# Performance work log

Measured on AMD Instinct MI355X. Metric: run time of the kernel, lower is better.

The kernel has to match this reference:

```python
import math
import jax
import jax.numpy as jnp
from jax import lax

D_MODEL = 2048
BATCH = 8
SEQ = 2048
DEPTH = 2

GRID_W = 64
CTX_LEN = 256
HEAD_DIM = 128
N_MIXERS = 4
GROUP_HEADS = D_MODEL // HEAD_DIM // N_MIXERS
GROUP_WIDTH = GROUP_HEADS * HEAD_DIM
MIX_WIDTH = N_MIXERS * GROUP_WIDTH
GQA_HEADS = GROUP_HEADS
GQA_KV_HEADS = GROUP_HEADS // 2
NA_HEADS = GROUP_HEADS
WIN_ROWS = 8
WIN_COLS = 16
DIFF_HEADS = GROUP_HEADS
DIFF_QK_DIM = HEAD_DIM // 2
SWA_HEADS = GROUP_HEADS
SWA_KV_HEADS = GROUP_HEADS // 2
WINDOW = 128
Q_BLOCK = 128
MLP_HIDDEN = 4 * D_MODEL
N_MOD = 6
ROPE_THETA = 10000.0
NORM_EPS = 1e-6
NEG_INF = -1e30
PROJ_HEADS = (GQA_HEADS, GQA_KV_HEADS, GQA_KV_HEADS, NA_HEADS, NA_HEADS, NA_HEADS, 2 * DIFF_HEADS, 2 * DIFF_HEADS, DIFF_HEADS, SWA_HEADS, SWA_KV_HEADS, SWA_KV_HEADS)
PROJ_DIMS = (HEAD_DIM, HEAD_DIM, HEAD_DIM, HEAD_DIM, HEAD_DIM, HEAD_DIM, DIFF_QK_DIM, DIFF_QK_DIM, HEAD_DIM, HEAD_DIM, HEAD_DIM, HEAD_DIM)
PROJ_WIDTH = sum(h * d for h, d in zip(PROJ_HEADS, PROJ_DIMS))


def rms_norm(x, g):
    xf = x.astype(jnp.float32)
    y = xf * lax.rsqrt(jnp.mean(xf * xf, axis=-1, keepdims=True) + NORM_EPS)
    return (y * g.astype(jnp.float32)).astype(x.dtype)


def modulate(h, shift, scale):
    return h * (1 + scale) + shift


def axial_rope(n_tok, dim):
    t = jnp.arange(n_tok)
    row = (t // GRID_W).astype(jnp.float32)
    col = (t % GRID_W).astype(jnp.float32)
    n_freq = dim // 4
    inv_freq = ROPE_THETA ** (-jnp.arange(n_freq, dtype=jnp.float32) / n_freq)
    ang = jnp.concatenate([row[:, None] * inv_freq, col[:, None] * inv_freq], axis=-1)
    return jnp.cos(ang), jnp.sin(ang)


def apply_rope(x, cos, sin):
    xf = x.astype(jnp.float32).reshape(*x.shape[:-1], -1, 2)
    x0, x1 = xf[..., 0], xf[..., 1]
    c = cos[None, :, None, :]
    s = sin[None, :, None, :]
    return jnp.stack([x0 * c - x1 * s, x0 * s + x1 * c], axis=-1).reshape(x.shape).astype(x.dtype)


def split_heads(p):
    parts, start = [], 0
    for h, d in zip(PROJ_HEADS, PROJ_DIMS):
        parts.append(p[..., start:start + h * d].reshape(*p.shape[:-1], h, d))
        start += h * d
    return parts


def to_blocks(a, size):
    b, s = a.shape[:2]
    return jnp.swapaxes(a.reshape(b, s // size, size, *a.shape[2:]), 0, 1)


def from_blocks(a):
    nb, b, size = a.shape[:3]
    return jnp.swapaxes(a, 0, 1).reshape(b, nb * size, *a.shape[3:])


def gqa_attend(q, k, v, bias=None, sink=None):
    b, nq, h, d = q.shape
    hkv = k.shape[2]
    g = h // hkv
    qg = q.reshape(b, nq, hkv, g, d)
    s = jnp.einsum('bqhgd,bkhd->bhgqk', qg, k).astype(jnp.float32) * (d ** -0.5)
    if bias is not None:
        s = s + bias
    if sink is not None:
        sk = jnp.broadcast_to(sink.astype(jnp.float32).reshape(1, hkv, g, 1, 1), s.shape[:-1] + (1,))
        p = jax.nn.softmax(jnp.concatenate([s, sk], axis=-1), axis=-1)[..., :-1]
    else:
        p = jax.nn.softmax(s, axis=-1)
    o = jnp.einsum('bhgqk,bkhd->bqhgd', p.astype(v.dtype), v)
    return o.reshape(b, nq, h * v.shape[-1])


def mixer_global_gqa(q, k, v, qc, kc, vc, gq, gk, cos, sin, with_ctx):
    q = apply_rope(rms_norm(q, gq), cos, sin)
    k = apply_rope(rms_norm(k, gk), cos, sin)
    kc = rms_norm(kc, gk)
    k_all = jnp.concatenate([k, kc], axis=1)
    v_all = jnp.concatenate([v, vc], axis=1)
    out = from_blocks(lax.map(lambda qb: gqa_attend(qb, k_all, v_all), to_blocks(q, Q_BLOCK)))
    out_c = gqa_attend(rms_norm(qc, gq), kc, vc) if with_ctx else None
    return out, out_c


def mixer_neighbourhood(q, k, v, qc, kc, vc, rpb, with_ctx):
    b, s, h, d = q.shape
    rows = s // GRID_W
    wr = min(WIN_ROWS, rows)
    wc = min(WIN_COLS, GRID_W)
    n_nb = wr * wc
    scale = d ** -0.5
    k_grid = k.reshape(b, rows, GRID_W, h, d)
    v_grid = v.reshape(b, rows, GRID_W, h, d)
    col = jnp.arange(GRID_W)
    col_idx = jnp.clip(col - wc // 2, 0, GRID_W - wc)[:, None] + jnp.arange(wc)[None, :]
    dcol = col_idx - col[:, None] + WIN_COLS - 1

    def row_block(args):
        r, qr = args
        r_start = jnp.clip(r - wr // 2, 0, rows - wr)
        kr = lax.dynamic_slice_in_dim(k_grid, r_start, wr, axis=1)[:, :, col_idx]
        vr = lax.dynamic_slice_in_dim(v_grid, r_start, wr, axis=1)[:, :, col_idx]
        drow = r_start + jnp.arange(wr) - r + WIN_ROWS - 1
        bias = rpb[:, drow[None, :, None], dcol[:, None, :]].astype(jnp.float32)
        s_nb = jnp.einsum('bqhd,biqjhd->bhqij', qr, kr).astype(jnp.float32) * scale + bias[None]
        s_cx = jnp.einsum('bqhd,bkhd->bhqk', qr, kc).astype(jnp.float32) * scale
        p = jax.nn.softmax(jnp.concatenate([s_nb.reshape(b, h, GRID_W, n_nb), s_cx], axis=-1), axis=-1).astype(v.dtype)
        o = (jnp.einsum('bhqij,biqjhd->bqhd', p[..., :n_nb].reshape(b, h, GRID_W, wr, wc), vr)
             + jnp.einsum('bhqk,bkhd->bqhd', p[..., n_nb:], vc))
        return o.reshape(b, GRID_W, h * d)

    out = from_blocks(lax.map(row_block, (jnp.arange(rows), to_blocks(q, GRID_W))))
    out_c = gqa_attend(qc, kc, vc) if with_ctx else None
    return out, out_c


def diff_attend(q, k, v, lam):
    s = jnp.einsum('bqhd,bkhd->bhqk', q, k).astype(jnp.float32) * (q.shape[-1] ** -0.5)
    a = jax.nn.softmax(s, axis=-1)
    p = (a[:, 0::2] - lam * a[:, 1::2]).astype(v.dtype)
    return jnp.einsum('bhqk,bkhd->bqhd', p, v)


def mixer_diff(q, k, v, qc, kc, vc, lq1, lk1, lq2, lk2, gsub, lam_init, cos, sin, with_ctx):
    f32 = jnp.float32
    lam = (jnp.exp(jnp.sum(lq1.astype(f32) * lk1.astype(f32)))
           - jnp.exp(jnp.sum(lq2.astype(f32) * lk2.astype(f32))) + lam_init)
    q = apply_rope(q, cos, sin)
    k = apply_rope(k, cos, sin)
    k_all = jnp.concatenate([k, kc], axis=1)
    v_all = jnp.concatenate([v, vc], axis=1)

    def post(o):
        return (rms_norm(o, gsub) * (1 - lam_init)).reshape(o.shape[0], o.shape[1], -1)

    out = from_blocks(lax.map(lambda qb: post(diff_attend(qb, k_all, v_all, lam)), to_blocks(q, Q_BLOCK)))
    out_c = post(diff_attend(qc, kc, vc, lam)) if with_ctx else None
    return out, out_c


def mixer_window_gqa(q, k, v, qc, kc, vc, sink, cos, sin, with_ctx):
    b, s = q.shape[:2]
    span = Q_BLOCK + 2 * WINDOW
    q = apply_rope(q, cos, sin)
    k = apply_rope(k, cos, sin)
    pad = ((0, 0), (WINDOW, WINDOW), (0, 0), (0, 0))
    k_pad = jnp.pad(k, pad)
    v_pad = jnp.pad(v, pad)
    ctx_bias = jnp.zeros((Q_BLOCK, kc.shape[1]), jnp.float32)

    def block(args):
        i, qb = args
        start = i * Q_BLOCK
        kb = lax.dynamic_slice_in_dim(k_pad, start, span, axis=1)
        vb = lax.dynamic_slice_in_dim(v_pad, start, span, axis=1)
        q_pos = start + jnp.arange(Q_BLOCK)
        k_pos = start - WINDOW + jnp.arange(span)
        valid = (k_pos[None, :] >= 0) & (k_pos[None, :] < s) & (jnp.abs(q_pos[:, None] - k_pos[None, :]) <= WINDOW)
        bias = jnp.concatenate([jnp.where(valid, 0.0, NEG_INF), ctx_bias], axis=-1)
        return gqa_attend(qb, jnp.concatenate([kb, kc], axis=1), jnp.concatenate([vb, vc], axis=1), bias=bias, sink=sink)

    out = from_blocks(lax.map(block, (jnp.arange(s // Q_BLOCK), to_blocks(q, Q_BLOCK))))
    out_c = gqa_attend(qc, kc, vc, sink=sink) if with_ctx else None
    return out, out_c


def squared_relu_mlp(h, w_up, w_down):
    return jnp.square(jax.nn.relu(h @ w_up)) @ w_down


def setup_inputs(seed: int = 0) -> dict:
    key = jax.random.key(seed)
    ks = iter(jax.random.split(key, 24))

    def nrm(shape, scale=1.0):
        return jax.random.normal(next(ks), shape, jnp.float32) * scale

    def gain(shape):
        return 1.0 + 0.1 * nrm(shape)

    L = DEPTH
    return {
        'x': nrm((BATCH, SEQ, D_MODEL)),
        'c': nrm((BATCH, D_MODEL)),
        'ctx': nrm((BATCH, CTX_LEN, D_MODEL)),
        'c_ctx': nrm((D_MODEL,)),
        'g_mix': gain((L, D_MODEL)),
        'g_mlp': gain((L, D_MODEL)),
        'w_mod': nrm((L, D_MODEL, N_MOD * D_MODEL), 0.5 * D_MODEL ** -0.5),
        'b_mod': nrm((L, N_MOD * D_MODEL), 0.02),
        'w_in': nrm((L, D_MODEL, PROJ_WIDTH), D_MODEL ** -0.5),
        'w_out': nrm((L, MIX_WIDTH, D_MODEL), MIX_WIDTH ** -0.5),
        'gqa_gq': gain((L, HEAD_DIM)),
        'gqa_gk': gain((L, HEAD_DIM)),
        'na_rpb': nrm((L, NA_HEADS, 2 * WIN_ROWS - 1, 2 * WIN_COLS - 1), 0.1),
        'diff_lq1': nrm((L, DIFF_QK_DIM), 0.1),
        'diff_lk1': nrm((L, DIFF_QK_DIM), 0.1),
        'diff_lq2': nrm((L, DIFF_QK_DIM), 0.1),
        'diff_lk2': nrm((L, DIFF_QK_DIM), 0.1),
        'diff_gsub': gain((L, HEAD_DIM)),
        'swa_sink': nrm((L, SWA_HEADS), 0.5),
        'w_up': nrm((L, D_MODEL, MLP_HIDDEN), D_MODEL ** -0.5),
        'w_down': nrm((L, MLP_HIDDEN, D_MODEL), MLP_HIDDEN ** -0.5),
        'g_final': gain((D_MODEL,)),
    }


def reference(x, c, ctx, c_ctx, g_mix, g_mlp, w_mod, b_mod, w_in, w_out, gqa_gq, gqa_gk, na_rpb,
              diff_lq1, diff_lk1, diff_lq2, diff_lk2, diff_gsub, swa_sink, w_up, w_down, g_final):
    b, s, _ = x.shape
    cos_h, sin_h = axial_rope(s, HEAD_DIM)
    cos_d, sin_d = axial_rope(s, DIFF_QK_DIM)
    cond_x = jax.nn.silu(c)
    cond_c = jax.nn.silu(c_ctx)
    for l in range(DEPTH):
        with_ctx = l < DEPTH - 1
        mod_x = (cond_x @ w_mod[l] + b_mod[l]).reshape(b, N_MOD, 1, D_MODEL)
        mod_c = (cond_c @ w_mod[l] + b_mod[l]).reshape(N_MOD, 1, D_MODEL)
        hx = modulate(rms_norm(x, g_mix[l]), mod_x[:, 0], mod_x[:, 1])
        hc = modulate(rms_norm(ctx, g_mix[l]), mod_c[0], mod_c[1])
        (aq, ak, av, bq, bk, bv, cq, ck, cv, dq, dk, dv) = split_heads(hx @ w_in[l])
        (aqc, akc, avc, bqc, bkc, bvc, cqc, ckc, cvc, dqc, dkc, dvc) = split_heads(hc @ w_in[l])
        oa, oa_c = mixer_global_gqa(aq, ak, av, aqc, akc, avc, gqa_gq[l], gqa_gk[l], cos_h, sin_h, with_ctx)
        ob, ob_c = mixer_neighbourhood(bq, bk, bv, bqc, bkc, bvc, na_rpb[l], with_ctx)
        oc, oc_c = mixer_diff(cq, ck, cv, cqc, ckc, cvc, diff_lq1[l], diff_lk1[l], diff_lq2[l], diff_lk2[l],
                              diff_gsub[l], 0.8 - 0.6 * math.exp(-0.3 * l), cos_d, sin_d, with_ctx)
        od, od_c = mixer_window_gqa(dq, dk, dv, dqc, dkc, dvc, swa_sink[l], cos_h, sin_h, with_ctx)
        x = x + mod_x[:, 2] * (jnp.concatenate([oa, ob, oc, od], axis=-1) @ w_out[l])
        x = x + mod_x[:, 5] * squared_relu_mlp(modulate(rms_norm(x, g_mlp[l]), mod_x[:, 3], mod_x[:, 4]), w_up[l], w_down[l])
        if with_ctx:
            ctx = ctx + mod_c[2] * (jnp.concatenate([oa_c, ob_c, oc_c, od_c], axis=-1) @ w_out[l])
            ctx = ctx + mod_c[5] * squared_relu_mlp(modulate(rms_norm(ctx, g_mlp[l]), mod_c[3], mod_c[4]), w_up[l], w_down[l])
    return rms_norm(x, g_final)
```

## Files before the change

### kernel.hip

```cpp
#include <hip/hip_runtime.h>
#include <hip/hip_cooperative_groups.h>
#include <cstdio>
#include <cstdint>
namespace cg = cooperative_groups;

constexpr int DM = 2048, NB = 8, SEQ = 2048, CTXL = 256, PW = 5120, HID = 8192, HIDP = HID + 64  , NMOD = 6, MODW = NMOD * DM;
constexpr int MX = NB * SEQ, MC = NB * CTXL, MT = MX + MC;
constexpr float NORM_EPS = 1e-6f;
constexpr int NWAVES = 8, NTHREADS = 512;
constexpr int LDS_BYTES = 147456;
constexpr size_t WIN_B = (size_t)PW * DM * 2, WOUT_B = (size_t)DM * DM * 2, WUP_B = (size_t)HID * DM * 2, WDN_B = (size_t)DM * HIDP * 2, WL_B = WIN_B + WOUT_B + WUP_B + WDN_B;
constexpr size_t WS_WT = 1u << 20;
constexpr size_t WS_MOD = WS_WT + 2 * WL_B;
constexpr size_t MOD_B = (size_t)2 * 9 * MODW * 4;
constexpr size_t WS_ROPE = WS_MOD + MOD_B;
constexpr size_t ROPE_B = (size_t)2048 * 64 * 4 * 2 + (size_t)2048 * 32 * 4 * 2;
constexpr size_t WS_X = WS_ROPE + ROPE_B;
constexpr size_t X_B = (size_t)MT * DM * 4;
constexpr size_t WS_H0 = WS_X + X_B;
constexpr size_t H0_B = (size_t)MT * DM * 2;
constexpr size_t WS_BIG = WS_H0 + H0_B;
constexpr size_t BIG_B = (size_t)MT * HIDP * 2;
constexpr size_t WS_P = WS_BIG, P_B = (size_t)MT * PW * 2;
constexpr size_t WS_AO = WS_P + P_B, AO_B = (size_t)MT * DM * 2;
static_assert(WS_AO + AO_B <= WS_BIG + BIG_B, "overlay");
constexpr size_t WS_STASH = WS_BIG + BIG_B, STASH_B = (size_t)256 * 2 * 256 * 128 * 4;
constexpr size_t WS_END = WS_STASH + STASH_B;
static_assert(WS_MOD % 256 == 0 && WS_ROPE % 256 == 0 && WS_X % 256 == 0 && WS_H0 % 256 == 0 && WS_BIG % 256 == 0 && WS_AO % 256 == 0 && WS_STASH % 256 == 0, "align");

typedef unsigned short bf16;
#define LAS __attribute__((address_space(3)))
__device__ __forceinline__ float bf2f(unsigned v) { return __builtin_bit_cast(float, v << 16); }
__device__ __forceinline__ unsigned f2bf(float f) { unsigned u = __builtin_bit_cast(unsigned, f); return (u + 0x7fffu + ((u >> 16) & 1u)) >> 16; }
__device__ __forceinline__ unsigned pk2(float lo, float hi) { return f2bf(lo) | (f2bf(hi) << 16); }
template <int K> __device__ __forceinline__ float sum_xor(float v) {
    if constexpr (K < 32) return v + __builtin_bit_cast(float, __builtin_amdgcn_ds_swizzle(__builtin_bit_cast(int, v), (K << 10) | 0x1f));
    else { const unsigned b = __builtin_bit_cast(unsigned, v); auto rr = __builtin_amdgcn_permlane32_swap(b, b, false, false); return __builtin_bit_cast(float, (unsigned)rr[0]) + __builtin_bit_cast(float, (unsigned)rr[1]); }
}
__device__ __forceinline__ float wave_sum(float v) {
    v = sum_xor<1>(v); v = sum_xor<2>(v); v = sum_xor<4>(v); v = sum_xor<8>(v); v = sum_xor<16>(v); v = sum_xor<32>(v);
    return v;
}
#define MK_COOP 1
#define RES_SP2 false
#define XB_TMO      128
#define XB_XCNT(j)  (256  + 64 * (j))
#define XB_XSUB(j)  (1280 + 64 * (j))
#define XB_XGEN(j)  (2304 + 64 * (j))
#define XB_TOP      3328
#define XB_TOPGEN   3392
#define XCD_BAR_WORDS 3456
#define XB_SPIN_CAP (1u << 18)

__device__ __forceinline__ unsigned xb_ld(unsigned* p)              { return __hip_atomic_load(p, __ATOMIC_RELAXED, __HIP_MEMORY_SCOPE_AGENT); }
__device__ __forceinline__ unsigned xb_add(unsigned* p, unsigned v) { return __hip_atomic_fetch_add(p, v, __ATOMIC_RELAXED, __HIP_MEMORY_SCOPE_AGENT); }
__device__ __forceinline__ unsigned xb_xcc_id() { return (unsigned)__builtin_amdgcn_s_getreg((3 << 11) | 20) & 0xFu; }
#define XB_SPIN(cond, bar) do { unsigned _sp = 0; while (cond) { __builtin_amdgcn_s_sleep(1); \
    if ((++_sp & 255u) == 0u) { if (xb_ld(&(bar)[XB_TMO])) break; if (_sp > XB_SPIN_CAP) { atomicAdd(&(bar)[XB_TMO], 1u); break; } } } } while (0)

struct XcdBarrier {
    unsigned* bar; unsigned x;
    volatile LAS unsigned* st;
};

__device__ __forceinline__ XcdBarrier xcd_barrier_post(unsigned* bar, volatile LAS unsigned* st) {
    XcdBarrier b; b.bar = bar; b.x = xb_xcc_id(); b.st = st;
    if (threadIdx.x == 0) (void)xb_add(&bar[XB_XCNT(b.x)], 1u);
// ... 51 lines not shown

__host__ __device__ __forceinline__ int lds_byte(int r, int c) { const int st = (r >> 4) * 2 + (c >> 5), rr = r & 15, cc = c & 31, ob = rr * 64 + cc * 2; return st * 1024 + (ob ^ (((ob >> 9) & 1) << 5)); }
__host__ __device__ __forceinline__ void stage_rc(int b, int& R, int& C) { const int st = b / 1024, sb = b % 1024, swz = sb ^ (((sb >> 9) & 1) << 5); R = (st >> 1) * 16 + swz / 64; C = (st & 1) * 32 + (swz % 64) / 2; }
__host__ __device__ __forceinline__ int perm32(int rho) { const int n = rho >> 4, i = rho & 15; return 8 * (i >> 2) + 4 * n + (i & 3); }

struct Unit { int pm, pn, ks; };
struct Gemm { const bf16_t* A; const bf16_t* Bt; int M, N, K, Kext; };

struct StaticOrder {
    int nM, nN, nwg, G, c, wgm;
    __host__ __device__ void init(int M, int N, int G_, int c_, int wgm_ = WGM) { nM = M / BM; nN = N / BM; nwg = nM * nN; G = G_; c = c_; wgm = wgm_; }
    __host__ __device__ bool next(int i, Unit& u) const {
        const long L = (long)i * G + c; if (L >= nwg) return false;
        int wgid = (int)L; { const int q = nwg / NXCD, r = nwg % NXCD, xcd = wgid % NXCD, off = wgid / NXCD; wgid = (xcd < r ? xcd * (q + 1) : r * (q + 1) + (xcd - r) * q) + off; }
        const int nig = wgm * nN, gid = wgid / nig, fm = gid * wgm, gsz = (nM - fm) < wgm ? (nM - fm) : wgm;
        u.pm = fm + ((wgid % nig) % gsz); u.pn = (wgid % nig) / gsz; u.ks = 0; return true;
    }
    __device__ __forceinline__ void a_ready(const Unit&) const {}
    __device__ __forceinline__ void done(const Unit&) const {}
};

__device__ __forceinline__ unsigned cvt_pk_bf16(float lo, float hi) { unsigned r; asm volatile("v_cvt_pk_bf16_f32 %0, %1, %2" : "=v"(r) : "v"(lo), "v"(hi)); return r; }
typedef float f32x2 __attribute__((ext_vector_type(2)));
template <int ACT> struct EpiStore {
    static constexpr bool PERM = true, AFTER_DRAIN = false;
    bf16_t* O; int ldc;
    __device__ __forceinline__ void operator()(const f32x4 (&acc)[2][2][4][2], const Unit& u, int wr, int wc, int fr, int fq) const {
        const int row0 = u.pm * BM + wr * 64 + fr; const int col0 = u.pn * BM + wc * 32 + 8 * fq;
#pragma unroll
        for (int ai = 0; ai < 2; ++ai)
#pragma unroll
            for (int m = 0; m < 4; ++m) { bf16_t* rowp = O + (size_t)(row0 + ai * HALF + m * 16) * ldc + col0;
#pragma unroll
                for (int bj = 0; bj < 2; ++bj) { f32x4 v0 = acc[ai][bj][m][0], v1 = acc[ai][bj][m][1];
                    if (ACT == 1) {
#pragma unroll
                        for (int e = 0; e < 4; ++e) { float a = fmaxf(v0[e], 0.f), b = fmaxf(v1[e], 0.f); v0[e] = a * a; v1[e] = b * b; } }
                    u32x4 w; w.x = cvt_pk_bf16(v0[0], v0[1]); w.y = cvt_pk_bf16(v0[2], v0[3]); w.z = cvt_pk_bf16(v1[0], v1[1]); w.w = cvt_pk_bf16(v1[2], v1[3]);
                    *(u32x4*)(rowp + bj * HALF) = w; } }
    }
};
struct EpiResid {
    static constexpr bool PERM = false, AFTER_DRAIN = false;
    const float* resX; const float* resC; float* out; const float* gate; bf16_t* xb;
    __device__ __forceinline__ void operator()(const f32x4 (&acc)[2][2][4][2], const Unit& u, int wr, int wc, int fr, int fq) const {
        const int batch = u.pm < 64 ? (u.pm >> 3) : 8;
        const float* res = u.pm < 64 ? resX + (size_t)u.pm * BM * 2048 : resC + (size_t)(u.pm - 64) * BM * 2048;
        float* o = out + (size_t)u.pm * BM * 2048;
        const int col0 = u.pn * BM + wc * 32 + 4 * fq;
        const float* gp = gate + (size_t)batch * 12288 + col0;
        f32x4 gv[2][2];
#pragma unroll
        for (int bj = 0; bj < 2; ++bj)
#pragma unroll
            for (int n = 0; n < 2; ++n) gv[bj][n] = *(const f32x4*)(gp + bj * HALF + n * 16);
#pragma unroll
        for (int ai = 0; ai < 2; ++ai)
#pragma unroll
          for (int mh = 0; mh < 2; ++mh) {
            f32x4 rv[2][2][2];
#pragma unroll
            for (int mm = 0; mm < 2; ++mm) { const int m = mh * 2 + mm; const size_t off = (size_t)(ai * HALF + wr * 64 + m * 16 + fr) * 2048 + col0;
#pragma unroll
                for (int bj = 0; bj < 2; ++bj)
#pragma unroll
                    for (int n = 0; n < 2; ++n) rv[mm][bj][n] = *(const f32x4*)(res + off + bj * HALF + n * 16); }
            __builtin_amdgcn_sched_barrier(0);
#pragma unroll
            for (int mm = 0; mm < 2; ++mm) { const int m = mh * 2 + mm; const size_t off = (size_t)(ai * HALF + wr * 64 + m * 16 + fr) * 2048 + col0;
#pragma unroll
                for (int bj = 0; bj < 2; ++bj)
#pragma unroll
                    for (int n = 0; n < 2; ++n) { const f32x4 y = rv[mm][bj][n] + gv[bj][n] * acc[ai][bj][m][n]; *(f32x4*)(o + off + bj * HALF + n * 16) = y;
                        if (xb) { typedef unsigned u32x2 __attribute__((ext_vector_type(2))); u32x2 w; w.x = cvt_pk_bf16(y[0], y[1]); w.y = cvt_pk_bf16(y[2], y[3]); *(u32x2*)(xb + (size_t)u.pm * BM * 2048 + off + bj * HALF + n * 16) = w; } } }
            __builtin_amdgcn_sched_barrier(0);
          }
    }
};

struct EpiPart {
    static constexpr bool PERM = false, AFTER_DRAIN = false;
    float* part; int pm0; size_t slice;
    __device__ __forceinline__ void operator()(const f32x4 (&acc)[2][2][4][2], const Unit& u, int wr, int wc, int fr, int fq) const {
        float* o = part + (size_t)u.ks * slice + (size_t)(u.pm - pm0) * BM * 2048;
        const int col0 = u.pn * BM + wc * 32 + 4 * fq;
#pragma unroll
        for (int ai = 0; ai < 2; ++ai)
#pragma unroll
            for (int m = 0; m < 4; ++m) { const size_t off = (size_t)(ai * HALF + wr * 64 + m * 16 + fr) * 2048 + col0;
#pragma unroll
                for (int bj = 0; bj < 2; ++bj)
#pragma unroll
                    for (int n = 0; n < 2; ++n) *(f32x4*)(o + off + bj * HALF + n * 16) = acc[ai][bj][m][n]; }
    }
};
struct SplitOrder {
    int pm0, nM, nN, NS, G, c;
    __host__ __device__ void init(int pm0_, int nM_, int nN_, int NS_, int G_, int c_) { pm0 = pm0_; nM = nM_; nN = nN_; NS = NS_; G = G_; c = c_; }
    __host__ __device__ bool next(int i, Unit& u) const {
        const long L = (long)i * G + c; if (L >= (long)nM * nN * NS) return false;
        const int t = (int)L / NS; u.ks = (int)L % NS; u.pm = pm0 + t % nM; u.pn = t / nM; return true;
    }
    __device__ __forceinline__ void a_ready(const Unit&) const {}
    __device__ __forceinline__ void done(const Unit&) const {}
};

struct EpiInProj {
    static constexpr bool PERM = true, AFTER_DRAIN = false;
    bf16_t* O; int ldc; const float* gq; const float* gk; const float* rope; PG8_LAS float* red;
    __device__ __forceinline__ void operator()(const f32x4 (&acc)[2][2][4][2], const Unit& u, int wr, int wc, int fr, int fq) const {
        const int pn = u.pn; const bool lat = u.pm < 64;
        const int kind = pn <= 2 ? 1 : ((pn >= 10 && pn <= 13) ? 2 : ((pn >= 16 && pn <= 18) ? 3 : 0));
        const int row0 = u.pm * BM + wr * 64 + fr; const int col0 = pn * BM + wc * 32 + 8 * fq;
        const bool do_rope = lat && kind != 0;
        f32x4 g0 = (f32x4){1.f, 1.f, 1.f, 1.f}, g1 = g0;
        if (kind == 1) {
// ... 11 lines not shown
        }
        const float* cosT = rope; const float* sinT = rope + 2048 * 64; int tw = 64, p0 = wc * 16 + 4 * fq;
        if (kind == 2) { cosT = rope + 2 * 2048 * 64; sinT = cosT + 2048 * 32; tw = 32; p0 = (wc & 1) * 16 + 4 * fq; }
        f32x4 csa[2][4], sna[2][4];
#pragma unroll
        for (int ai = 0; ai < 2; ++ai)
#pragma unroll
            for (int m = 0; m < 4; ++m) { csa[ai][m] = (f32x4){1.f, 1.f, 1.f, 1.f}; sna[ai][m] = (f32x4){0.f, 0.f, 0.f, 0.f};
                if (do_rope) { const int pos = (row0 + ai * HALF + m * 16) & 2047; csa[ai][m] = *(const f32x4*)(cosT + pos * tw + p0); sna[ai][m] = *(const f32x4*)(sinT + pos * tw + p0); } }
        __builtin_amdgcn_sched_barrier(0);
#pragma unroll
        for (int ai = 0; ai < 2; ++ai)
#pragma unroll
            for (int m = 0; m < 4; ++m) { const int row = row0 + ai * HALF + m * 16; bf16_t* rowp = O + ((size_t)(pn * 2) * ldc + row) * 128 + wc * 32 + 8 * fq;
                const f32x4 cs = csa[ai][m], sn = sna[ai][m];
#pragma unroll
                for (int bj = 0; bj < 2; ++bj) { f32x4 v0 = acc[ai][bj][m][0], v1 = acc[ai][bj][m][1];
                    if (kind == 1) { const f32x4 t = *(const PG8_LAS f32x4*)(red + ((ai * HALF + wr * 64 + m * 16 + fr) * 2 + bj) * 4);
                        const float r = 1.0f / sqrtf(((t[0] + t[1]) + (t[2] + t[3])) * (1.0f / 128.0f) + 1e-6f); v0 = v0 * r * g0; v1 = v1 * r * g1; }
                    if (kind != 0) { const f32x4 a = v0, b = v1;
                        v0[0] = a[0] * cs[0] - a[1] * sn[0]; v0[1] = a[0] * sn[0] + a[1] * cs[0]; v0[2] = a[2] * cs[1] - a[3] * sn[1]; v0[3] = a[2] * sn[1] + a[3] * cs[1];
                        v1[0] = b[0] * cs[2] - b[1] * sn[2]; v1[1] = b[0] * sn[2] + b[1] * cs[2]; v1[2] = b[2] * cs[3] - b[3] * sn[3]; v1[3] = b[2] * sn[3] + b[3] * cs[3]; }
                    u32x4 w; w.x = cvt_pk_bf16(v0[0], v0[1]); w.y = cvt_pk_bf16(v0[2], v0[3]); w.z = cvt_pk_bf16(v1[0], v1[1]); w.w = cvt_pk_bf16(v1[2], v1[3]);
                    *(u32x4*)(rowp + (size_t)bj * ldc * 128) = w; } }
    }
};
template <class Epi, class Sched, bool ALIGN_EPI = false, bool SP2 = false>
__device__ __forceinline__ void gemm_phase(PG8_LAS unsigned char* lds, const Gemm g, const Sched& S, const Epi& E) {
    int tid_ = threadIdx.x; asm volatile("" : "+v"(tid_));
    const int tid = tid_, wid = __builtin_amdgcn_readfirstlane(tid >> 6), lane = tid & 63, wr = wid >> 2, wc = wid & 3, fr = lane & 15, fq = lane >> 4;
    const int K = g.K, nt = g.Kext / BK; const size_t sstep = (size_t)g.Kext * 2;
    unsigned voffA[2], voffB[2];
#pragma unroll
    for (int i = 0; i < 2; ++i) { int R, C; stage_rc(tid * 16 + i * 8192, R, C); const int Rb = Epi::PERM ? ((R & ~31) + perm32(R & 31)) : R;
        voffA[i] = (unsigned)(R * K + C) * 2u; voffB[i] = (unsigned)(Rb * K + C) * 2u; }
    const size_t kstep = (size_t)(BK * 2);
    const size_t hstep = (size_t)HALF * K * 2;
    const size_t tstep = 2 * hstep;
    const unsigned ldsw = (unsigned)wid * 1024u;
    const int aoff = lds_byte(wr * 64 + fr, fq * 8), boff = lds_byte(wc * 32 + fr, fq * 8);
#define PG8_SA(b, h) (((b) * 2 + (h)) * HTB)
#define PG8_SB(b, h) ((4 + (b) * 2 + (h)) * HTB)
#define PG8_STAGE(bufoff, gbase, voff) do { _Pragma("unroll") for (int _i = 0; _i < 2; ++_i) \
        __builtin_amdgcn_global_load_lds((const unsigned*)((const char*)(gbase) + (voff)[_i]), (PG8_LAS unsigned*)(lds + (bufoff) + ldsw + _i * 8192), 16, 0, 0); } while (0)
#define PG8_LDA(dst, b, h) do { _Pragma("unroll") for (int m = 0; m < 4; ++m) _Pragma("unroll") for (int k = 0; k < 2; ++k) dst[m][k] = *(const PG8_LAS bf16x8*)(lds + PG8_SA(b, h) + aoff + m * 2048 + k * 1024); } while (0)
#define PG8_LDB(dst, b, h) do { _Pragma("unroll") for (int n = 0; n < 2; ++n) _Pragma("unroll") for (int k = 0; k < 2; ++k) dst[n][k] = *(const PG8_LAS bf16x8*)(lds + PG8_SB(b, h) + boff + n * 2048 + k * 1024); } while (0)
#define PG8_MMA(ai, bj, At, Bt) do { __builtin_amdgcn_s_setprio(1); _Pragma("unroll") for (int m = 0; m < 4; ++m) _Pragma("unroll") for (int n = 0; n < 2; ++n) _Pragma("unroll") for (int k = 0; k < 2; ++k) \
// ... 446 lines not shown
                for (int i = 0; i < 4; ++i)
#pragma unroll
                    for (int j = 0; j < 4; ++j) acc[r][j] += cv[i] * w[i][j]; }
        }
#pragma unroll
        for (int r = 0; r < 9; ++r)
#pragma unroll
            for (int j = 0; j < 4; ++j) { float v = acc[r][j]; v = sum_xor<8>(v); v = sum_xor<16>(v); v = sum_xor<32>(v); if (lane < 8) part[(wave * 9 + r) * 32 + c4 * 4 + j] = v; }
        __syncthreads();
        if (tid < 288) { const int r = tid >> 5, n = tid & 31; float s = 0.f;
#pragma unroll
            for (int w = 0; w < 8; ++w) s += part[(w * 9 + r) * 32 + n];
            MOD[(size_t)(l * 9 + r) * MODW + n0 + n] = s + a.in[I_BMOD][l * MODW + n0 + n]; }
        __syncthreads();
    }
    weight_transposes(a, lds_, 0, vcu, G); weight_transposes(a, lds_, 1, vcu, G);
    float* cosH = (float*)(a.ws + WS_ROPE); float* sinH = cosH + 2048 * 64; float* cosD = sinH + 2048 * 64; float* sinD = cosD + 2048 * 32;
    for (int i = blockIdx.x * NTHREADS + tid; i < 2048 * 96; i += G * NTHREADS) {
        if (i < 2048 * 64) { const int t = i >> 6, p = i & 63; const float pos = (float)(p < 32 ? (t >> 6) : (t & 63)); const float f = powf(10000.0f, -(float)(p & 31) / 32.0f); const float ang = pos * f; cosH[i] = cosf(ang); sinH[i] = sinf(ang); }
        else { const int k = i - 2048 * 64, t = k >> 5, p = k & 31; const float pos = (float)(p < 16 ? (t >> 6) : (t & 63)); const float f = powf(10000.0f, -(float)(p & 15) / 16.0f); const float ang = pos * f; cosD[k] = cosf(ang); sinD[k] = sinf(ang); }
    }
}

__device__ __forceinline__ void phase_norm(const float* xa, const float* xb, int M, const float* g, const float* modl, int shift_slot, int scale_slot, bf16* out, const float* part, const float* pgate, float* wb, bool xb_src, int G, int vcu) {
    int tid_ = threadIdx.x; asm volatile("" : "+v"(tid_)); const int lane = tid_ & 63, wave = tid_ >> 6; const int gw = vcu * NWAVES + wave, NGW = G * NWAVES;
    for (int m = gw; m < M; m += NGW) {
        const float* xr = m < MX ? xa + (size_t)m * DM : xb + (size_t)(m - MX) * DM; const int b = m < MX ? (m >> 11) : 8;
        const f32x4g* xp = (const f32x4g*)xr + lane; f32x4g v[8]; float s = 0.f;
        if (xb_src && m < MX) { const unsigned long long* bp = (const unsigned long long*)(out + (size_t)m * DM) + lane;
#pragma unroll
            for (int j = 0; j < 8; ++j) { const unsigned long long w = bp[64 * j]; v[j].x = bf2f((unsigned)w & 0xffffu); v[j].y = bf2f(((unsigned)w) >> 16); v[j].z = bf2f((unsigned)(w >> 32) & 0xffffu); v[j].w = bf2f((unsigned)(w >> 48)); } }
        else {
#pragma unroll
            for (int j = 0; j < 8; ++j) v[j] = xp[64 * j]; }
        if (part != nullptr && m >= MX) { const f32x4g* pp = (const f32x4g*)(part + (size_t)(m - MX) * DM) + lane; const f32x4g* pg = (const f32x4g*)pgate + lane;
#pragma unroll
            for (int j = 0; j < 8; ++j) { const f32x4g q = (pp[64 * j] + pp[64 * j + (size_t)MC * DM / 4]) + (pp[64 * j + 2 * ((size_t)MC * DM / 4)] + pp[64 * j + 3 * ((size_t)MC * DM / 4)]); v[j] += pg[64 * j] * q; }
            if (wb != nullptr) { f32x4g* wp = (f32x4g*)(wb + (size_t)(m - MX) * DM) + lane;
#pragma unroll
                for (int j = 0; j < 8; ++j) wp[64 * j] = v[j]; } }
#pragma unroll
        for (int j = 0; j < 8; ++j) s += (v[j].x * v[j].x + v[j].y * v[j].y) + (v[j].z * v[j].z + v[j].w * v[j].w);
        const float rstd = 1.0f / sqrtf(wave_sum(s) * (1.0f / DM) + NORM_EPS);
        const f32x4g* gp = (const f32x4g*)g + lane; const f32x4g* shp = (const f32x4g*)(modl + (size_t)b * MODW + shift_slot * DM) + lane; const f32x4g* scp = (const f32x4g*)(modl + (size_t)b * MODW + scale_slot * DM) + lane;
        unsigned long long* o8 = (unsigned long long*)(out + (size_t)m * DM) + lane;
#pragma unroll
        for (int j = 0; j < 8; ++j) { const f32x4g gg = gp[64 * j], sh = shp[64 * j], sc = scp[64 * j]; const f32x4g y = (v[j] * rstd) * gg * (sc + 1.0f) + sh;
            o8[64 * j] = (unsigned long long)pk2(y.x, y.y) | ((unsigned long long)pk2(y.z, y.w) << 32); }
    }
}
__device__ __forceinline__ void phase_final(const float* x, const float* g, float* out, int G, int vcu) {
    int tid_ = threadIdx.x; asm volatile("" : "+v"(tid_)); const int lane = tid_ & 63, wave = tid_ >> 6; const int gw = vcu * NWAVES + wave, NGW = G * NWAVES;
    for (int m = gw; m < MX; m += NGW) {
        const f32x4g* xp = (const f32x4g*)(x + (size_t)m * DM) + lane; f32x4g v[8]; float s = 0.f;
#pragma unroll
        for (int j = 0; j < 8; ++j) { v[j] = xp[64 * j]; s += (v[j].x * v[j].x + v[j].y * v[j].y) + (v[j].z * v[j].z + v[j].w * v[j].w); }
        const float rstd = 1.0f / sqrtf(wave_sum(s) * (1.0f / DM) + NORM_EPS);
        const f32x4g* gp = (const f32x4g*)g + lane; f32x4g* op = (f32x4g*)(out + (size_t)m * DM) + lane;
#pragma unroll
        for (int j = 0; j < 8; ++j) op[64 * j] = (v[j] * rstd) * gp[64 * j];
    }
}

__device__ __forceinline__ void phase_qkprep(bf16* P, const float* gq, const float* gk, const float* rope, int G, int vcu) {
    int tid_ = threadIdx.x; asm volatile("" : "+v"(tid_)); const int lane = tid_ & 63, wave = tid_ >> 6; const int gw = vcu * NWAVES + wave, NGW = G * NWAVES;
    const float* cosH = rope; const float* sinH = cosH + 2048 * 64; const float* cosD = sinH + 2048 * 64; const float* sinD = cosD + 2048 * 32;
    const float gq0 = gq[2 * lane], gq1 = gq[2 * lane + 1], gk0 = gk[2 * lane], gk1 = gk[2 * lane + 1];
    for (int m = gw; m < MT; m += NGW) {
        const bool lat = m < MX; const int pos = m & 2047;
        unsigned* row = (unsigned*)(P + (size_t)m * PW) + lane;
        float cH = 1.f, sH = 0.f, cD = 1.f, sD = 0.f;
        if (lat) { cH = cosH[pos * 64 + lane]; sH = sinH[pos * 64 + lane]; cD = cosD[pos * 32 + (lane & 31)]; sD = sinD[pos * 32 + (lane & 31)]; }
#pragma unroll
        for (int blk = 0; blk < 6; ++blk) {
            const unsigned w = row[blk * 64]; float x0 = bf2f(w & 0xffffu), x1 = bf2f(w >> 16);
            const float ss = wave_sum(x0 * x0 + x1 * x1); const float rn = 1.0f / sqrtf(ss * (1.0f / 128.0f) + NORM_EPS);
            x0 = x0 * rn * (blk < 4 ? gq0 : gk0); x1 = x1 * rn * (blk < 4 ? gq1 : gk1);
            const float y0 = x0 * cH - x1 * sH, y1 = x0 * sH + x1 * cH;
            row[blk * 64] = pk2(y0, y1);
// ... 81 lines not shown
#define REP_PRO 1
#endif
#ifndef REP_SYNC
#define REP_SYNC 1
#endif
#ifndef REP_NORM
#define REP_NORM 1
#endif
#ifndef REP_INQK
#define REP_INQK 1
#endif
#ifndef REP_DN
#define REP_DN 1
#endif
#ifndef DN_WGM
#define DN_WGM 4
#endif
#ifndef USE_XB
#define USE_XB 0
#endif
#ifndef RES_SP2
#define RES_SP2 true
#endif
#ifndef MK_COOP
#define MK_COOP 1
#endif
constexpr int N_PHASES = 18;
__global__ void __launch_bounds__(NTHREADS) fwd_kernel(Args a) {
    extern __shared__ __attribute__((aligned(16))) unsigned char lds[];
    cg::grid_group grid = cg::this_grid();
    const int G = gridDim.x, bx = blockIdx.x;
    const int vcu = (G % 8 == 0) ? (bx % 8) * (G / 8) + bx / 8 : bx;
#define IN(k) (a.ph_lo <= (k) && (k) < a.ph_hi)
#define SEAM(k) do { if (IN(k) && IN((k) + 1)) for (int rs_ = 0; rs_ < REP_SYNC; ++rs_) { if (a.ph_lo < 0) grid.sync(); else xcd_barrier(xbar); }     } while (0)
    unsigned char* ws = a.ws;
    volatile LAS unsigned* xst = (volatile LAS unsigned*)((LAS unsigned char*)lds + 131072 + 64);
    if (threadIdx.x < 2) xst[threadIdx.x] = 0u;
    __syncthreads();
    XcdBarrier xbar; xbar.bar = (unsigned*)ws; xbar.x = 0; xbar.st = nullptr;
    if (a.ph_hi - a.ph_lo > 1) xbar = xcd_barrier_post((unsigned*)ws, xst);
    #if PHMASK & 1
    if (IN(0)) for (int rep_ = 0; rep_ < REP_PRO; ++rep_) phase_prologue(a, lds, G, vcu);
#endif
    SEAM(0);
    for (int l = 0; l < 2; ++l) {
        const int pb = 1 + 8 * l;
        asm volatile("" : "+s"(ws));
        float* X = (float*)(ws + WS_X); bf16* H0 = (bf16*)(ws + WS_H0); bf16* P = (bf16*)(ws + WS_P); bf16* AO = (bf16*)(ws + WS_AO); bf16* HM = (bf16*)(ws + WS_BIG);
        const float* modl = (const float*)(ws + WS_MOD) + (size_t)l * 9 * MODW;
        const bf16* Win = (const bf16*)(ws + WS_WT + (size_t)l * WL_B); const bf16* Wout = (const bf16*)((const unsigned char*)Win + WIN_B);
        const bf16* Wup = (const bf16*)((const unsigned char*)Wout + WOUT_B); const bf16* Wdn = (const bf16*)((const unsigned char*)Wup + WUP_B);
        const float* rX = l == 0 ? a.in[I_X] : X; const float* rC = l == 0 ? a.in[I_CTX] : X + (size_t)MX * DM;
        const int M2 = l == 0 ? MT : MX;
#if PHMASK & 2
        if (IN(pb + 0)) for (int rep_ = 0; rep_ < REP_NORM; ++rep_) phase_norm(rX, rC, MT, a.in[I_GMIX] + l * DM, modl, 0, 1, H0, l == 1 ? (const float*)(ws + WS_STASH) : nullptr, (const float*)(ws + WS_MOD) + 8 * MODW + 5 * DM, nullptr, USE_XB && l == 1, G, vcu);
#endif
        SEAM(pb + 0);
        for (int rq_ = 0; rq_ < REP_INQK; ++rq_) {
#if PHMASK & 4
        if (IN(pb + 1)) for (int rep_ = 0; rep_ < REP_IN; ++rep_) { pg8::Gemm g{H0, Win, MT, PW, DM, DM}; pg8::StaticOrder S; S.init(MT, PW, G, bx); pg8::EpiInProj E{P, MT, a.in[I_GQ] + l * 128, a.in[I_GK] + l * 128, (const float*)(ws + WS_ROPE), (LAS float*)((LAS unsigned char*)lds + 131072 + 1024)};
            pg8::gemm_phase<pg8::EpiInProj, pg8::StaticOrder, true, true>((LAS unsigned char*)lds, g, S, E); }
#endif
        SEAM(pb + 1);
        }
#if PHMASK & 16
        if (IN(pb + 3)) for (int rep_ = 0; rep_ < REP_ATT; ++rep_) phase_attention(a, l, lds, G, vcu);
#endif
        SEAM(pb + 3);
#if PHMASK & 32
        if (IN(pb + 4)) {
            { pg8::Gemm g{AO, Wout, MX, DM, DM, DM}; pg8::StaticOrder S; S.init(MX, DM, G, bx); pg8::EpiResid E{rX, rC, X, modl + 2 * DM, USE_XB ? H0 : nullptr};
              pg8::gemm_phase<pg8::EpiResid, pg8::StaticOrder, true, RES_SP2>((LAS unsigned char*)lds, g, S, E); }
            if (l == 0) {
              pg8::Gemm g{AO, Wout, MT, DM, DM, DM / 4}; pg8::SplitOrder S; S.init(MX / 256, MC / 256, DM / 256, 4, G, bx); pg8::EpiPart E{(float*)(ws + WS_STASH), MX / 256, (size_t)MC * DM};
              pg8::gemm_phase<pg8::EpiPart, pg8::SplitOrder, true, true>((LAS unsigned char*)lds, g, S, E); }
        }
#endif
        SEAM(pb + 4);
#if PHMASK & 64
        if (IN(pb + 5)) for (int rep_ = 0; rep_ < REP_NORM; ++rep_) phase_norm(X, l == 0 ? a.in[I_CTX] : X + (size_t)MX * DM, M2, a.in[I_GMLP] + l * DM, modl, 3, 4, H0, l == 0 ? (const float*)(ws + WS_STASH) : nullptr, (const float*)(ws + WS_MOD) + 8 * MODW + 2 * DM, l == 0 ? X + (size_t)MX * DM : nullptr, USE_XB != 0, G, vcu);
#endif
        SEAM(pb + 5);
#if PHMASK & 128
        if (IN(pb + 6)) for (int rep_ = 0; rep_ < REP_UP; ++rep_) { pg8::Gemm g{H0, Wup, M2, HID, DM, DM}; pg8::StaticOrder S; S.init(M2, HID, G, bx); pg8::EpiStore<1> E{HM, HIDP};
            pg8::gemm_phase<pg8::EpiStore<1>, pg8::StaticOrder, true, true>((LAS unsigned char*)lds, g, S, E); }
#endif
        SEAM(pb + 6);
#if PHMASK & 256
        if (IN(pb + 7)) {
            for (int rd_ = 0; rd_ < REP_DN; ++rd_) { pg8::Gemm g{HM, Wdn, MX, DM, HIDP, HID}; pg8::StaticOrder S; S.init(MX, DM, G, bx, DN_WGM); pg8::EpiResid E{X, X + (size_t)MX * DM, rd_ + 1 < REP_DN ? a.out : X, modl + 5 * DM, (USE_XB && l == 0) ? H0 : nullptr};
              pg8::gemm_phase<pg8::EpiResid, pg8::StaticOrder, true, RES_SP2>((LAS unsigned char*)lds, g, S, E); }
            if (l == 0) {
              pg8::Gemm g{HM, Wdn, MT, DM, HIDP, HID / 4}; pg8::SplitOrder S; S.init(MX / 256, MC / 256, DM / 256, 4, G, bx); pg8::EpiPart E{(float*)(ws + WS_STASH), MX / 256, (size_t)MC * DM};
              pg8::gemm_phase<pg8::EpiPart, pg8::SplitOrder, true, true>((LAS unsigned char*)lds, g, S, E); }
        }
#endif
        SEAM(pb + 7);
    }
#if PHMASK & 512
    if (IN(17)) phase_final((const float*)(ws + WS_X), a.in[I_GFIN], a.out, G, vcu);
#endif
#undef IN
#undef SEAM
}

extern "C" void kernel_launch(void* const* d_in, const int* in_sizes, int n_in, void* d_out, int out_size, void* d_ws, size_t ws_size, hipStream_t stream) {
    static int grid = 0;
    if (grid == 0) {
        if (n_in != 22 || out_size != MX * DM || ws_size < WS_END) { fprintf(stderr, "kernel_launch: unexpected shapes (n_in %d out %d ws %zu need %zu)\n", n_in, out_size, ws_size, (size_t)WS_END); grid = -1; return; }
        int dev = 0, cus = 0, per_cu = 0;
        hipGetDevice(&dev); hipDeviceGetAttribute(&cus, hipDeviceAttributeMultiprocessorCount, dev);
        if (hipFuncSetAttribute((const void*)fwd_kernel, hipFuncAttributeMaxDynamicSharedMemorySize, LDS_BYTES) != hipSuccess) { fprintf(stderr, "kernel_launch: hipFuncSetAttribute failed\n"); grid = -1; return; }
        if (hipOccupancyMaxActiveBlocksPerMultiprocessor(&per_cu, (const void*)fwd_kernel, NTHREADS, LDS_BYTES) != hipSuccess || per_cu < 1) { fprintf(stderr, "kernel_launch: occupancy query gave %d\n", per_cu); per_cu = 1; }
        (void)hipGetLastError();
        grid = cus * per_cu;
        fprintf(stderr, "kernel_launch: grid %d (cus %d x %d)\n", grid, cus, per_cu);
    }
    if (grid < 0) return;
    (void)hipMemsetAsync(d_ws, 0, 16384, stream);
    Args a{};
    for (int i = 0; i < 22; ++i) a.in[i] = (const float*)d_in[i];
    a.out = (float*)d_out; a.ws = (unsigned char*)d_ws;
#if MK_COOP
// ... 9 lines not shown
```

Before: 4.250 ms.

## Store residual stream in bf16 and fuse bf16 residual epilogues

The residual stream X moves from fp32 to bf16 in the workspace. New bf16 residual epilogues for the out-projection and down-projection GEMMs read and write it, and the norm and final phases now read bf16 rows. The aim is to halve residual-stream memory traffic in these bandwidth-heavy epilogues and norms, and to drop the separate bf16 copy (xb) written alongside X. It also adds optional non-temporal stores, a chunked K-split ordering for the down projection, and turns on the SP2 residual path by removing the RES_SP2=false define. The cost is precision: rounding the residual accumulation to bf16 after each layer can raise error.

```diff
diff --git a/kernel.hip b/kernel.hip
--- a/kernel.hip
+++ b/kernel.hip
@@ -42,7 +42,7 @@
     return v;
 }
 #define MK_COOP 1
-#define RES_SP2 false
+
 #define XB_TMO      128
 #define XB_XCNT(j)  (256  + 64 * (j))
 #define XB_XSUB(j)  (1280 + 64 * (j))
@@ -140,6 +140,11 @@
 
 __device__ __forceinline__ unsigned cvt_pk_bf16(float lo, float hi) { unsigned r; asm volatile("v_cvt_pk_bf16_f32 %0, %1, %2" : "=v"(r) : "v"(lo), "v"(hi)); return r; }
 typedef float f32x2 __attribute__((ext_vector_type(2)));
+#ifdef EPI_NT
+#define EPI_ST(T, p, v) __builtin_nontemporal_store((v), (T*)(p))
+#else
+#define EPI_ST(T, p, v) (*(T*)(p) = (v))
+#endif
 template <int ACT> struct EpiStore {
     static constexpr bool PERM = true, AFTER_DRAIN = false;
     bf16_t* O; int ldc;
@@ -155,7 +160,7 @@
 #pragma unroll
                         for (int e = 0; e < 4; ++e) { float a = fmaxf(v0[e], 0.f), b = fmaxf(v1[e], 0.f); v0[e] = a * a; v1[e] = b * b; } }
                     u32x4 w; w.x = cvt_pk_bf16(v0[0], v0[1]); w.y = cvt_pk_bf16(v0[2], v0[3]); w.z = cvt_pk_bf16(v1[0], v1[1]); w.w = cvt_pk_bf16(v1[2], v1[3]);
-                    *(u32x4*)(rowp + bj * HALF) = w; } }
+                    EPI_ST(u32x4, rowp + bj * HALF, w); } }
     }
 };
 struct EpiResid {
@@ -189,7 +194,7 @@
 #pragma unroll
                 for (int bj = 0; bj < 2; ++bj)
 #pragma unroll
-                    for (int n = 0; n < 2; ++n) { const f32x4 y = rv[mm][bj][n] + gv[bj][n] * acc[ai][bj][m][n]; *(f32x4*)(o + off + bj * HALF + n * 16) = y;
+                    for (int n = 0; n < 2; ++n) { const f32x4 y = rv[mm][bj][n] + gv[bj][n] * acc[ai][bj][m][n]; EPI_ST(f32x4, o + off + bj * HALF + n * 16, y);
                         if (xb) { typedef unsigned u32x2 __attribute__((ext_vector_type(2))); u32x2 w; w.x = cvt_pk_bf16(y[0], y[1]); w.y = cvt_pk_bf16(y[2], y[3]); *(u32x2*)(xb + (size_t)u.pm * BM * 2048 + off + bj * HALF + n * 16) = w; } } }
             __builtin_amdgcn_sched_barrier(0);
           }
@@ -209,7 +214,7 @@
 #pragma unroll
                 for (int bj = 0; bj < 2; ++bj)
 #pragma unroll
-                    for (int n = 0; n < 2; ++n) *(f32x4*)(o + off + bj * HALF + n * 16) = acc[ai][bj][m][n]; }
+                    for (int n = 0; n < 2; ++n) EPI_ST(f32x4, o + off + bj * HALF + n * 16, acc[ai][bj][m][n]); }
     }
 };
 struct SplitOrder {
@@ -267,7 +272,59 @@
                         v0[0] = a[0] * cs[0] - a[1] * sn[0]; v0[1] = a[0] * sn[0] + a[1] * cs[0]; v0[2] = a[2] * cs[1] - a[3] * sn[1]; v0[3] = a[2] * sn[1] + a[3] * cs[1];
                         v1[0] = b[0] * cs[2] - b[1] * sn[2]; v1[1] = b[0] * sn[2] + b[1] * cs[2]; v1[2] = b[2] * cs[3] - b[3] * sn[3]; v1[3] = b[2] * sn[3] + b[3] * cs[3]; }
                     u32x4 w; w.x = cvt_pk_bf16(v0[0], v0[1]); w.y = cvt_pk_bf16(v0[2], v0[3]); w.z = cvt_pk_bf16(v1[0], v1[1]); w.w = cvt_pk_bf16(v1[2], v1[3]);
-                    *(u32x4*)(rowp + (size_t)bj * ldc * 128) = w; } }
+                    EPI_ST(u32x4, rowp + (size_t)bj * ldc * 128, w); } }
+    }
+};
+
+struct ChunkOrder {
+    StaticOrder S; int nr, nch;
+    __host__ __device__ void init(int M, int N, int G_, int c_, int wgm_, int nch_) { S.init(M, N, G_, c_, wgm_); nr = (S.nwg + G_ - 1) / G_; nch = nch_; }
+    __host__ __device__ bool next(int i, Unit& u) const { const int ch = i / nr; if (ch >= nch) return false; const bool ok = S.next(i - ch * nr, u); u.ks = ch; return ok; }
+    __device__ __forceinline__ void a_ready(const Unit&) const {}
+    __device__ __forceinline__ void done(const Unit&) const {}
+};
+
+template <bool RES_F32> struct EpiResidB {
+    static constexpr bool PERM = true, AFTER_DRAIN = false;
+    const float* resf; const bf16_t* resh; bf16_t* out; const float* gate;
+    __device__ __forceinline__ void operator()(const f32x4 (&acc)[2][2][4][2], const Unit& u, int wr, int wc, int fr, int fq) const {
+        const int batch = u.pm >> 3;
+        int rl = wr * 64 + fr; asm volatile("" : "+v"(rl));
+        const size_t rbase = (size_t)u.pm * BM * 2048;
+        bf16_t* o = out + (size_t)u.pm * BM * 2048;
+        const int col0 = u.pn * BM + wc * 32 + 8 * fq;
+        const float* gp = gate + (size_t)batch * 12288 + col0;
+        f32x4 gv[2][2];
+#pragma unroll
+        for (int bj = 0; bj < 2; ++bj)
+#pragma unroll
+            for (int n = 0; n < 2; ++n) gv[bj][n] = *(const f32x4*)(gp + bj * HALF + 4 * n);
+        constexpr int NB = RES_F32 ? 1 : 2;
+#pragma unroll
+        for (int ai = 0; ai < 2; ++ai)
+#pragma unroll
+          for (int mbi = 0; mbi < 4 / NB; ++mbi) { const int mb = mbi * NB;
+            f32x4 rf[NB][2][2]; u32x4 rw[NB][2];
+#pragma unroll
+            for (int mm = 0; mm < NB; ++mm) { const int m = mb + mm; const size_t off = (size_t)(ai * HALF + m * 16 + rl) * 2048 + col0;
+#pragma unroll
+                for (int bj = 0; bj < 2; ++bj) {
+                    if constexpr (RES_F32) { const float* rp = resf + rbase + off + bj * HALF; rf[mm][bj][0] = *(const f32x4*)rp; rf[mm][bj][1] = *(const f32x4*)(rp + 4); }
+                    else rw[mm][bj] = *(const u32x4*)(resh + rbase + off + bj * HALF); } }
+            __builtin_amdgcn_sched_barrier(0);
+#pragma unroll
+            for (int mm = 0; mm < NB; ++mm) { const int m = mb + mm; const size_t off = (size_t)(ai * HALF + m * 16 + rl) * 2048 + col0;
+#pragma unroll
+                for (int bj = 0; bj < 2; ++bj) { f32x4 r0, r1;
+                    if constexpr (RES_F32) { r0 = rf[mm][bj][0]; r1 = rf[mm][bj][1]; }
+                    else { const u32x4 w = rw[mm][bj];
+                        r0 = (f32x4){__builtin_bit_cast(float, w.x << 16), __builtin_bit_cast(float, w.x & 0xffff0000u), __builtin_bit_cast(float, w.y << 16), __builtin_bit_cast(float, w.y & 0xffff0000u)};
+                        r1 = (f32x4){__builtin_bit_cast(float, w.z << 16), __builtin_bit_cast(float, w.z & 0xffff0000u), __builtin_bit_cast(float, w.w << 16), __builtin_bit_cast(float, w.w & 0xffff0000u)}; }
+                    const f32x4 y0 = r0 + gv[bj][0] * acc[ai][bj][m][0], y1 = r1 + gv[bj][1] * acc[ai][bj][m][1];
+                    u32x4 w2; w2.x = cvt_pk_bf16(y0[0], y0[1]); w2.y = cvt_pk_bf16(y0[2], y0[3]); w2.z = cvt_pk_bf16(y1[0], y1[1]); w2.w = cvt_pk_bf16(y1[2], y1[3]);
+                    EPI_ST(u32x4, o + off + bj * HALF, w2); } }
+            __builtin_amdgcn_sched_barrier(0);
+          }
     }
 };
 template <class Epi, class Sched, bool ALIGN_EPI = false, bool SP2 = false>
@@ -760,23 +817,23 @@
     }
 }
 
-__device__ __forceinline__ void phase_norm(const float* xa, const float* xb, int M, const float* g, const float* modl, int shift_slot, int scale_slot, bf16* out, const float* part, const float* pgate, float* wb, bool xb_src, int G, int vcu) {
+__device__ __forceinline__ void phase_norm(const void* xa, bool xa_bf16, const void* xb, bool xb_bf16, int M, const float* g, const float* modl, int shift_slot, int scale_slot, bf16* out, const float* part, const float* pgate, bf16* wb, int G, int vcu) {
     int tid_ = threadIdx.x; asm volatile("" : "+v"(tid_)); const int lane = tid_ & 63, wave = tid_ >> 6; const int gw = vcu * NWAVES + wave, NGW = G * NWAVES;
     for (int m = gw; m < M; m += NGW) {
-        const float* xr = m < MX ? xa + (size_t)m * DM : xb + (size_t)(m - MX) * DM; const int b = m < MX ? (m >> 11) : 8;
-        const f32x4g* xp = (const f32x4g*)xr + lane; f32x4g v[8]; float s = 0.f;
-        if (xb_src && m < MX) { const unsigned long long* bp = (const unsigned long long*)(out + (size_t)m * DM) + lane;
+        const int b = m < MX ? (m >> 11) : 8; const bool isb = m < MX ? xa_bf16 : xb_bf16; const size_t ro = m < MX ? (size_t)m * DM : (size_t)(m - MX) * DM; const void* src = m < MX ? xa : xb;
+        f32x4g v[8]; float s = 0.f;
+        if (isb) { const unsigned long long* bp = (const unsigned long long*)((const bf16*)src + ro) + lane;
 #pragma unroll
             for (int j = 0; j < 8; ++j) { const unsigned long long w = bp[64 * j]; v[j].x = bf2f((unsigned)w & 0xffffu); v[j].y = bf2f(((unsigned)w) >> 16); v[j].z = bf2f((unsigned)(w >> 32) & 0xffffu); v[j].w = bf2f((unsigned)(w >> 48)); } }
-        else {
+        else { const f32x4g* xp = (const f32x4g*)((const float*)src + ro) + lane;
 #pragma unroll
             for (int j = 0; j < 8; ++j) v[j] = xp[64 * j]; }
         if (part != nullptr && m >= MX) { const f32x4g* pp = (const f32x4g*)(part + (size_t)(m - MX) * DM) + lane; const f32x4g* pg = (const f32x4g*)pgate + lane;
 #pragma unroll
             for (int j = 0; j < 8; ++j) { const f32x4g q = (pp[64 * j] + pp[64 * j + (size_t)MC * DM / 4]) + (pp[64 * j + 2 * ((size_t)MC * DM / 4)] + pp[64 * j + 3 * ((size_t)MC * DM / 4)]); v[j] += pg[64 * j] * q; }
-            if (wb != nullptr) { f32x4g* wp = (f32x4g*)(wb + (size_t)(m - MX) * DM) + lane;
-#pragma unroll
-                for (int j = 0; j < 8; ++j) wp[64 * j] = v[j]; } }
+            if (wb != nullptr) { unsigned long long* wp = (unsigned long long*)(wb + (size_t)(m - MX) * DM) + lane;
+#pragma unroll
+                for (int j = 0; j < 8; ++j) wp[64 * j] = (unsigned long long)pk2(v[j].x, v[j].y) | ((unsigned long long)pk2(v[j].z, v[j].w) << 32); } }
 #pragma unroll
         for (int j = 0; j < 8; ++j) s += (v[j].x * v[j].x + v[j].y * v[j].y) + (v[j].z * v[j].z + v[j].w * v[j].w);
         const float rstd = 1.0f / sqrtf(wave_sum(s) * (1.0f / DM) + NORM_EPS);
@@ -787,12 +844,13 @@
             o8[64 * j] = (unsigned long long)pk2(y.x, y.y) | ((unsigned long long)pk2(y.z, y.w) << 32); }
     }
 }
-__device__ __forceinline__ void phase_final(const float* x, const float* g, float* out, int G, int vcu) {
+__device__ __forceinline__ void phase_final(const bf16* x, const float* g, float* out, int G, int vcu) {
     int tid_ = threadIdx.x; asm volatile("" : "+v"(tid_)); const int lane = tid_ & 63, wave = tid_ >> 6; const int gw = vcu * NWAVES + wave, NGW = G * NWAVES;
     for (int m = gw; m < MX; m += NGW) {
-        const f32x4g* xp = (const f32x4g*)(x + (size_t)m * DM) + lane; f32x4g v[8]; float s = 0.f;
-#pragma unroll
-        for (int j = 0; j < 8; ++j) { v[j] = xp[64 * j]; s += (v[j].x * v[j].x + v[j].y * v[j].y) + (v[j].z * v[j].z + v[j].w * v[j].w); }
+        const unsigned long long* bp = (const unsigned long long*)(x + (size_t)m * DM) + lane; f32x4g v[8]; float s = 0.f;
+#pragma unroll
+        for (int j = 0; j < 8; ++j) { const unsigned long long w = bp[64 * j]; v[j].x = bf2f((unsigned)w & 0xffffu); v[j].y = bf2f(((unsigned)w) >> 16); v[j].z = bf2f((unsigned)(w >> 32) & 0xffffu); v[j].w = bf2f((unsigned)(w >> 48));
+            s += (v[j].x * v[j].x + v[j].y * v[j].y) + (v[j].z * v[j].z + v[j].w * v[j].w); }
         const float rstd = 1.0f / sqrtf(wave_sum(s) * (1.0f / DM) + NORM_EPS);
         const f32x4g* gp = (const f32x4g*)g + lane; f32x4g* op = (f32x4g*)(out + (size_t)m * DM) + lane;
 #pragma unroll
@@ -920,6 +978,9 @@
 #ifndef RES_SP2
 #define RES_SP2 true
 #endif
+#ifndef DN_KCH
+#define DN_KCH 1
+#endif
 #ifndef MK_COOP
 #define MK_COOP 1
 #endif
@@ -944,14 +1005,13 @@
     for (int l = 0; l < 2; ++l) {
         const int pb = 1 + 8 * l;
         asm volatile("" : "+s"(ws));
-        float* X = (float*)(ws + WS_X); bf16* H0 = (bf16*)(ws + WS_H0); bf16* P = (bf16*)(ws + WS_P); bf16* AO = (bf16*)(ws + WS_AO); bf16* HM = (bf16*)(ws + WS_BIG);
+        bf16* X = (bf16*)(ws + WS_X); bf16* H0 = (bf16*)(ws + WS_H0); bf16* P = (bf16*)(ws + WS_P); bf16* AO = (bf16*)(ws + WS_AO); bf16* HM = (bf16*)(ws + WS_BIG);
         const float* modl = (const float*)(ws + WS_MOD) + (size_t)l * 9 * MODW;
         const bf16* Win = (const bf16*)(ws + WS_WT + (size_t)l * WL_B); const bf16* Wout = (const bf16*)((const unsigned char*)Win + WIN_B);
         const bf16* Wup = (const bf16*)((const unsigned char*)Wout + WOUT_B); const bf16* Wdn = (const bf16*)((const unsigned char*)Wup + WUP_B);
-        const float* rX = l == 0 ? a.in[I_X] : X; const float* rC = l == 0 ? a.in[I_CTX] : X + (size_t)MX * DM;
         const int M2 = l == 0 ? MT : MX;
 #if PHMASK & 2
-        if (IN(pb + 0)) for (int rep_ = 0; rep_ < REP_NORM; ++rep_) phase_norm(rX, rC, MT, a.in[I_GMIX] + l * DM, modl, 0, 1, H0, l == 1 ? (const float*)(ws + WS_STASH) : nullptr, (const float*)(ws + WS_MOD) + 8 * MODW + 5 * DM, nullptr, USE_XB && l == 1, G, vcu);
+        if (IN(pb + 0)) for (int rep_ = 0; rep_ < REP_NORM; ++rep_) phase_norm(l == 0 ? (const void*)a.in[I_X] : (const void*)X, l == 1, l == 0 ? (const void*)a.in[I_CTX] : (const void*)(X + (size_t)MX * DM), l == 1, MT, a.in[I_GMIX] + l * DM, modl, 0, 1, H0, l == 1 ? (const float*)(ws + WS_STASH) : nullptr, (const float*)(ws + WS_MOD) + 8 * MODW + 5 * DM, nullptr, G, vcu);
 #endif
         SEAM(pb + 0);
         for (int rq_ = 0; rq_ < REP_INQK; ++rq_) {
@@ -967,8 +1027,9 @@
         SEAM(pb + 3);
 #if PHMASK & 32
         if (IN(pb + 4)) {
-            { pg8::Gemm g{AO, Wout, MX, DM, DM, DM}; pg8::StaticOrder S; S.init(MX, DM, G, bx); pg8::EpiResid E{rX, rC, X, modl + 2 * DM, USE_XB ? H0 : nullptr};
-              pg8::gemm_phase<pg8::EpiResid, pg8::StaticOrder, true, RES_SP2>((LAS unsigned char*)lds, g, S, E); }
+            { pg8::Gemm g{AO, Wout, MX, DM, DM, DM}; pg8::ChunkOrder S; S.init(MX, DM, G, bx, 8, 1);
+              if (l == 0) { pg8::EpiResidB<true> E{a.in[I_X], nullptr, X, modl + 2 * DM}; pg8::gemm_phase<pg8::EpiResidB<true>, pg8::ChunkOrder, true, RES_SP2>((LAS unsigned char*)lds, g, S, E); }
+              else { pg8::EpiResidB<false> E{nullptr, X, X, modl + 2 * DM}; pg8::gemm_phase<pg8::EpiResidB<false>, pg8::ChunkOrder, true, RES_SP2>((LAS unsigned char*)lds, g, S, E); } }
             if (l == 0) {
               pg8::Gemm g{AO, Wout, MT, DM, DM, DM / 4}; pg8::SplitOrder S; S.init(MX / 256, MC / 256, DM / 256, 4, G, bx); pg8::EpiPart E{(float*)(ws + WS_STASH), MX / 256, (size_t)MC * DM};
               pg8::gemm_phase<pg8::EpiPart, pg8::SplitOrder, true, true>((LAS unsigned char*)lds, g, S, E); }
@@ -976,7 +1037,7 @@
 #endif
         SEAM(pb + 4);
 #if PHMASK & 64
-        if (IN(pb + 5)) for (int rep_ = 0; rep_ < REP_NORM; ++rep_) phase_norm(X, l == 0 ? a.in[I_CTX] : X + (size_t)MX * DM, M2, a.in[I_GMLP] + l * DM, modl, 3, 4, H0, l == 0 ? (const float*)(ws + WS_STASH) : nullptr, (const float*)(ws + WS_MOD) + 8 * MODW + 2 * DM, l == 0 ? X + (size_t)MX * DM : nullptr, USE_XB != 0, G, vcu);
+        if (IN(pb + 5)) for (int rep_ = 0; rep_ < REP_NORM; ++rep_) phase_norm(X, true, l == 0 ? (const void*)a.in[I_CTX] : (const void*)(X + (size_t)MX * DM), l == 1, M2, a.in[I_GMLP] + l * DM, modl, 3, 4, H0, l == 0 ? (const float*)(ws + WS_STASH) : nullptr, (const float*)(ws + WS_MOD) + 8 * MODW + 2 * DM, l == 0 ? X + (size_t)MX * DM : nullptr, G, vcu);
 #endif
         SEAM(pb + 5);
 #if PHMASK & 128
@@ -986,8 +1047,9 @@
         SEAM(pb + 6);
 #if PHMASK & 256
         if (IN(pb + 7)) {
-            for (int rd_ = 0; rd_ < REP_DN; ++rd_) { pg8::Gemm g{HM, Wdn, MX, DM, HIDP, HID}; pg8::StaticOrder S; S.init(MX, DM, G, bx, DN_WGM); pg8::EpiResid E{X, X + (size_t)MX * DM, rd_ + 1 < REP_DN ? a.out : X, modl + 5 * DM, (USE_XB && l == 0) ? H0 : nullptr};
-              pg8::gemm_phase<pg8::EpiResid, pg8::StaticOrder, true, RES_SP2>((LAS unsigned char*)lds, g, S, E); }
+            { const int nch = (((MX / 256) * (DM / 256)) % G == 0) ? DN_KCH : 1;
+              pg8::Gemm g{HM, Wdn, MX, DM, HIDP, HID / nch}; pg8::ChunkOrder S; S.init(MX, DM, G, bx, DN_WGM, nch); pg8::EpiResidB<false> E{nullptr, X, X, modl + 5 * DM};
+              pg8::gemm_phase<pg8::EpiResidB<false>, pg8::ChunkOrder, true, RES_SP2>((LAS unsigned char*)lds, g, S, E); }
             if (l == 0) {
               pg8::Gemm g{HM, Wdn, MT, DM, HIDP, HID / 4}; pg8::SplitOrder S; S.init(MX / 256, MC / 256, DM / 256, 4, G, bx); pg8::EpiPart E{(float*)(ws + WS_STASH), MX / 256, (size_t)MC * DM};
               pg8::gemm_phase<pg8::EpiPart, pg8::SplitOrder, true, true>((LAS unsigned char*)lds, g, S, E); }
@@ -996,7 +1058,7 @@
         SEAM(pb + 7);
     }
 #if PHMASK & 512
-    if (IN(17)) phase_final((const float*)(ws + WS_X), a.in[I_GFIN], a.out, G, vcu);
+    if (IN(17)) phase_final((const bf16*)(ws + WS_X), a.in[I_GFIN], a.out, G, vcu);
 #endif
 #undef IN
 #undef SEAM
```

New measurement: 4.054 ms. 4.6% less time.
